# Kernel optimization log

Measured on AMD Instinct MI355X. Metric: run time of the kernel, lower is better.

The kernel has to match this reference:

```python
"""Two-layer hybrid decoder trunk (causal).

Layer 0 (even): RMSNorm -> one combined input projection whose columns are split between
  mixer A (RWKV-7 time mixing, 8 heads x 64) and mixer B (short gated conv, 8 groups x 64);
  outputs concatenated -> one output projection -> residual.
Layer 1 (odd): RMSNorm -> mixer C (S5 diagonal complex SSM, 64 groups of 16 channels, 64 complex
  states per group, ZOH, associative scan) + D skip + GLU -> residual.
Every layer: RMSNorm -> squared-ReLU MLP (4*D) -> residual; then per-layer embedding
  h += (p[i] @ W_p) * sigmoid(RMSNorm(h) @ W_g). Final RMSNorm.

Inputs: x (BATCH, SEQ, D_MODEL) f32, p (DEPTH, BATCH, SEQ, 256) f32, plus parameters.
Output: (BATCH, SEQ, D_MODEL).
"""
import math
import jax, jax.numpy as jnp
from jax import lax

D_MODEL = 1024
BATCH = 1
SEQ = 16384
DEPTH = 2

D_RWKV = D_MODEL // 2
RWKV_HEAD = 64
RWKV_HEADS = D_RWKV // RWKV_HEAD
D_CONV = D_MODEL - D_RWKV
CONV_WIDTH = 3
LORA_W = 64
LORA_A = 64
LORA_G = 128
D_IN_A = 3 * D_RWKV + LORA_W + LORA_A + LORA_G
D_IN_B = 3 * D_CONV
D_IN = D_IN_A + D_IN_B
GN_EPS = 64e-5
SSM_GROUP = 16
SSM_GROUPS = D_MODEL // SSM_GROUP
SSM_STATE = 64
SSM_CHUNK = 128
D_FF = 4 * D_MODEL
D_PLE = 256
RMS_EPS = 1e-6


def rms_norm(x, g):
    xf = x.astype(jnp.float32)
    y = xf * lax.rsqrt(jnp.mean(xf * xf, axis=-1, keepdims=True) + RMS_EPS)
    return (y * g.astype(jnp.float32)).astype(x.dtype)


def shift_prev(x, n=1):
    return jnp.pad(x, ((0, 0), (n, 0), (0, 0)))[:, :x.shape[1]]


def rwkv7_recurrence(r, w, k, v, a, b):
    bsz, _, heads, n = r.shape

    def step(s, inp):
        r_t, w_t, k_t, v_t, a_t, b_t = inp
        sa = jnp.einsum('bhij,bhj->bhi', s, a_t)
        s = s * w_t[:, :, None, :] + sa[..., :, None] * b_t[..., None, :] + v_t[..., :, None] * k_t[..., None, :]
        return s, jnp.einsum('bhij,bhj->bhi', s, r_t)

    xs = tuple(jnp.moveaxis(t, 1, 0) for t in (r, w, k, v, a, b))
    s0 = jnp.zeros((bsz, heads, n, n), jnp.float32)
    _, y = lax.scan(step, s0, xs)
    return jnp.moveaxis(y, 0, 1)


def rwkv_conv_mixer(hn, w_in, shift_mu, w0, w_lora_up, a0, a_lora_up, g_lora_up,
                    k_k, k_a, r_k, ln_w, ln_b, conv_w, w_out):
    bsz, t, _ = hn.shape
    f32 = jnp.float32
    z = hn @ w_in
    za, zb = z[..., :D_IN_A], z[..., D_IN_A:]
    za = za + shift_mu * (shift_prev(za) - za)
    r, k, v, xw, xa, xg = jnp.split(
        za, [D_RWKV, 2 * D_RWKV, 3 * D_RWKV, 3 * D_RWKV + LORA_W, 3 * D_RWKV + LORA_W + LORA_A], axis=-1)
    w_log = -jax.nn.softplus(-(w0 + jnp.tanh(xw) @ w_lora_up)) - 0.5
    decay = jnp.exp(-jnp.exp(w_log.astype(f32)))
    a = jax.nn.sigmoid(a0 + xa @ a_lora_up)
    g = jax.nn.sigmoid(xg) @ g_lora_up

    def heads(u):
        return u.reshape(bsz, t, RWKV_HEADS, RWKV_HEAD).astype(f32)

    kk = heads(k * k_k)
    kk = kk / jnp.maximum(jnp.sqrt(jnp.sum(kk * kk, axis=-1, keepdims=True)), 1e-12)
    k = k * (1.0 + (a - 1.0) * k_a)
    r_h, k_h, v_h, a_h = heads(r), heads(k), heads(v), heads(a)
    y = rwkv7_recurrence(r_h, heads(decay), k_h, v_h, -kk, kk * a_h)
    mu = jnp.mean(y, axis=-1, keepdims=True)
    var = jnp.mean(jnp.square(y - mu), axis=-1, keepdims=True)
    y = (y - mu) * lax.rsqrt(var + GN_EPS)
    y = y * ln_w.reshape(RWKV_HEADS, RWKV_HEAD).astype(f32) + ln_b.reshape(RWKV_HEADS, RWKV_HEAD).astype(f32)
    bonus = jnp.sum(r_h * k_h * r_k.astype(f32), axis=-1, keepdims=True) * v_h
    y_a = ((y + bonus).reshape(bsz, t, D_RWKV) * g.astype(f32)).astype(hn.dtype)
    b_gate, c_gate, xin = jnp.split(zb, 3, axis=-1)
    u = c_gate * xin
    conv = conv_w[0] * u + conv_w[1] * shift_prev(u, 1) + conv_w[2] * shift_prev(u, 2)
    y_b = b_gate * conv
    return jnp.concatenate([y_a, y_b], axis=-1) @ w_out


def _affine_combine(e1, e2):
    a1, b1 = e1
    a2, b2 = e2
    return a2 * a1, a2 * b1 + b2


def s5_mixer(hn, lambda_re, lambda_im, log_step, b_re, b_im, c_re, c_im, d_skip, glu_w1, glu_w2):
    bsz, t, _ = hn.shape
    f32, c64 = jnp.float32, jnp.complex64
    u = hn.astype(f32).reshape(bsz, t, SSM_GROUPS, SSM_GROUP)
    lam = lax.complex(jnp.minimum(lambda_re.astype(f32), -1e-4), lambda_im.astype(f32))
    step = jnp.exp(log_step.astype(f32))[:, None]
    lam_bar = jnp.exp(lam * step)
    b_bar = ((lam_bar - 1.0) / lam)[..., None] * lax.complex(b_re.astype(f32), b_im.astype(f32))
    c = lax.complex(c_re.astype(f32), c_im.astype(f32))
    n_chunks = t // SSM_CHUNK
    u_chunks = u.reshape(bsz, n_chunks, SSM_CHUNK, SSM_GROUPS, SSM_GROUP).transpose(1, 2, 0, 3, 4)

    def chunk_step(h_prev, u_c):
        bu = jnp.einsum('gpc,lbgc->lbgp', b_bar, u_c.astype(c64))
        a_cum, h_loc = lax.associative_scan(_affine_combine, (jnp.broadcast_to(lam_bar, bu.shape), bu), axis=0)
        states = h_loc + a_cum * h_prev[None]
        y_c = jnp.real(jnp.einsum('gcp,lbgp->lbgc', c, states))
        return states[-1], y_c

    h0 = jnp.zeros((bsz, SSM_GROUPS, SSM_STATE), c64)
    _, y = lax.scan(chunk_step, h0, u_chunks)
    y = y.transpose(2, 0, 1, 3, 4).reshape(bsz, t, SSM_GROUPS, SSM_GROUP)
    y = (y + d_skip.reshape(SSM_GROUPS, SSM_GROUP).astype(f32) * u).reshape(bsz, t, D_MODEL)
    y = jax.nn.gelu(y).astype(hn.dtype)
    return (y @ glu_w1) * jax.nn.sigmoid(y @ glu_w2)


def sqrelu_mlp(hn, ffn_up, ffn_down):
    return jnp.square(jax.nn.relu(hn @ ffn_up)) @ ffn_down


def setup_inputs(seed: int = 0) -> dict:
    key = jax.random.key(seed)
    ks = iter(jax.random.split(key, 64))

    def nrm(shape, scale):
        return jax.random.normal(next(ks), shape, jnp.float32) * scale

    def gain(n):
        return 1.0 + nrm((n,), 0.02)

    d = D_MODEL
    ratio = jnp.arange(D_RWKV, dtype=jnp.float32) / (D_RWKV - 1)
    inp = {}
    inp['x'] = nrm((BATCH, SEQ, d), 1.0)
    inp['p'] = nrm((DEPTH, BATCH, SEQ, D_PLE), 1.0)
    inp['l0_norm_mix'] = gain(d)
    inp['l0_w_in'] = nrm((d, D_IN), d ** -0.5)
    inp['l0_shift_mu'] = jax.random.uniform(next(ks), (D_IN_A,), jnp.float32)
    inp['l0_w0'] = -6.5 + 5.0 * ratio ** 0.85 + nrm((D_RWKV,), 0.1)
    inp['l0_w_lora_up'] = nrm((LORA_W, D_RWKV), 0.1 * LORA_W ** -0.5)
    inp['l0_a0'] = nrm((D_RWKV,), 0.1)
    inp['l0_a_lora_up'] = nrm((LORA_A, D_RWKV), 0.1 * LORA_A ** -0.5)
    inp['l0_g_lora_up'] = nrm((LORA_G, D_RWKV), LORA_G ** -0.5)
    inp['l0_k_k'] = 0.85 + nrm((D_RWKV,), 0.02)
    inp['l0_k_a'] = 1.0 + nrm((D_RWKV,), 0.02)
    inp['l0_r_k'] = nrm((RWKV_HEADS, RWKV_HEAD), 0.1)
    inp['l0_ln_w'] = gain(D_RWKV)
    inp['l0_ln_b'] = nrm((D_RWKV,), 0.02)
    inp['l0_conv_w'] = nrm((CONV_WIDTH, D_CONV), CONV_WIDTH ** -0.5)
    inp['l0_w_out'] = nrm((d, d), d ** -0.5)
    inp['l0_norm_ffn'] = gain(d)
    inp['l0_ffn_up'] = nrm((d, D_FF), d ** -0.5)
    inp['l0_ffn_down'] = nrm((D_FF, d), D_FF ** -0.5)
    inp['l0_norm_ple'] = gain(d)
    inp['l0_ple_gate'] = nrm((d, d), d ** -0.5)
    inp['l0_ple_proj'] = nrm((D_PLE, d), D_PLE ** -0.5)
    inp['l1_norm_mix'] = gain(d)
    inp['l1_lambda_re'] = -0.5 + nrm((SSM_GROUPS, SSM_STATE), 0.01)
    inp['l1_lambda_im'] = math.pi * jnp.arange(SSM_STATE, dtype=jnp.float32)[None, :] + nrm((SSM_GROUPS, SSM_STATE), 0.01)
    inp['l1_log_step'] = jax.random.uniform(next(ks), (SSM_GROUPS,), jnp.float32, math.log(1e-3), math.log(1e-1))
    inp['l1_b_re'] = nrm((SSM_GROUPS, SSM_STATE, SSM_GROUP), (2 * SSM_GROUP) ** -0.5)
    inp['l1_b_im'] = nrm((SSM_GROUPS, SSM_STATE, SSM_GROUP), (2 * SSM_GROUP) ** -0.5)
    inp['l1_c_re'] = nrm((SSM_GROUPS, SSM_GROUP, SSM_STATE), SSM_STATE ** -0.5)
    inp['l1_c_im'] = nrm((SSM_GROUPS, SSM_GROUP, SSM_STATE), SSM_STATE ** -0.5)
    inp['l1_d_skip'] = nrm((d,), 1.0)
    inp['l1_glu_w1'] = nrm((d, d), d ** -0.5)
    inp['l1_glu_w2'] = nrm((d, d), d ** -0.5)
    inp['l1_norm_ffn'] = gain(d)
    inp['l1_ffn_up'] = nrm((d, D_FF), d ** -0.5)
    inp['l1_ffn_down'] = nrm((D_FF, d), D_FF ** -0.5)
    inp['l1_norm_ple'] = gain(d)
    inp['l1_ple_gate'] = nrm((d, d), d ** -0.5)
    inp['l1_ple_proj'] = nrm((D_PLE, d), D_PLE ** -0.5)
    inp['norm_final'] = gain(d)
    return inp


def reference(x, p,
              l0_norm_mix, l0_w_in, l0_shift_mu, l0_w0, l0_w_lora_up, l0_a0, l0_a_lora_up, l0_g_lora_up,
              l0_k_k, l0_k_a, l0_r_k, l0_ln_w, l0_ln_b, l0_conv_w, l0_w_out,
              l0_norm_ffn, l0_ffn_up, l0_ffn_down, l0_norm_ple, l0_ple_gate, l0_ple_proj,
              l1_norm_mix, l1_lambda_re, l1_lambda_im, l1_log_step, l1_b_re, l1_b_im, l1_c_re, l1_c_im,
              l1_d_skip, l1_glu_w1, l1_glu_w2,
              l1_norm_ffn, l1_ffn_up, l1_ffn_down, l1_norm_ple, l1_ple_gate, l1_ple_proj,
              norm_final):
    mix_fns = [rwkv_conv_mixer, s5_mixer]
    mix_params = [
        (l0_w_in, l0_shift_mu, l0_w0, l0_w_lora_up, l0_a0, l0_a_lora_up, l0_g_lora_up,
         l0_k_k, l0_k_a, l0_r_k, l0_ln_w, l0_ln_b, l0_conv_w, l0_w_out),
        (l1_lambda_re, l1_lambda_im, l1_log_step, l1_b_re, l1_b_im, l1_c_re, l1_c_im,
         l1_d_skip, l1_glu_w1, l1_glu_w2),
    ]
    norm_mix = [l0_norm_mix, l1_norm_mix]
    norm_ffn = [l0_norm_ffn, l1_norm_ffn]
    ffn = [(l0_ffn_up, l0_ffn_down), (l1_ffn_up, l1_ffn_down)]
    norm_ple = [l0_norm_ple, l1_norm_ple]
    ple = [(l0_ple_gate, l0_ple_proj), (l1_ple_gate, l1_ple_proj)]

    h = x
    for i in range(DEPTH):
        h = h + mix_fns[i % 2](rms_norm(h, norm_mix[i]), *mix_params[i])
        h = h + sqrelu_mlp(rms_norm(h, norm_ffn[i]), *ffn[i])
        gate = jax.nn.sigmoid(rms_norm(h, norm_ple[i]) @ ple[i][0])
        h = h + (p[i] @ ple[i][1]) * gate
    return rms_norm(h, norm_final)
```

## Files before the change

kernel.hip:

```cpp
#include <hip/hip_runtime.h>
#include <hip/hip_cooperative_groups.h>
#include <cstdio>
#include <cstdint>
namespace pg8 {
#define PG8_LAS __attribute__((address_space(3)))
typedef unsigned short bf16_t;
typedef short bf16x8 __attribute__((ext_vector_type(8)));
typedef float f32x4 __attribute__((ext_vector_type(4)));
typedef unsigned u32x4 __attribute__((ext_vector_type(4)));
constexpr int BM = 256, BK = 64, HALF = 128, HTB = HALF * BK * 2  , STAGE_BYTES = 8 * HTB, NXCD = 8, WGM = 8;

__host__ __device__ __forceinline__ int lds_byte(int r, int c) { const int st = (r >> 4) * 2 + (c >> 5), rr = r & 15, cc = c & 31, ob = rr * 64 + cc * 2; return st * 1024 + (ob ^ (((ob >> 9) & 1) << 5)); }
__host__ __device__ __forceinline__ void stage_rc(int b, int& R, int& C) { const int st = b / 1024, sb = b % 1024, swz = sb ^ (((sb >> 9) & 1) << 5); R = (st >> 1) * 16 + swz / 64; C = (st & 1) * 32 + (swz % 64) / 2; }
__host__ __device__ __forceinline__ int perm32(int rho) { const int n = rho >> 4, i = rho & 15; return 8 * (i >> 2) + 4 * n + (i & 3); }

struct Unit { int pm, pn; };
struct Gemm { const bf16_t* A; const bf16_t* Bt; int M, N, K; };

struct StaticOrder {
    int nM, nN, nwg, G, c;
    __host__ __device__ void init(int M, int N, int G_, int c_) { nM = M / BM; nN = N / BM; nwg = nM * nN; G = G_; c = c_; }
    __host__ __device__ bool next(int i, Unit& u) const {
        const long L = (long)i * G + c; if (L >= nwg) return false;
        int wgid = (int)L; { const int q = nwg / NXCD, r = nwg % NXCD, xcd = wgid % NXCD, off = wgid / NXCD; wgid = (xcd < r ? xcd * (q + 1) : r * (q + 1) + (xcd - r) * q) + off; }
// ... 479 lines not shown
            cb[m] = *(const LAS bf16x4*)(sl + 2 * 2048 + sg_ * 128 + RW_SW(sg_, (fr & 3) * 2 + (q >> 1)) + (q & 1) * 8); \
            ck[m] = *(const LAS bf16x4*)(sl + 3 * 2048 + sg_ * 128 + RW_SW(sg_, (fr & 3) * 2 + (q >> 1)) + (q & 1) * 8); \
            cg[m] = *(const LAS f32x4*)(sl + 4 * 2048 + gs_ * 128 + RW_SW(gs_, ((16 * m + 4 * q) & 31) >> 2)); } \
        { const int s0_ = fr >> 2, s1_ = 4 + (fr >> 2), s2_ = 8 + (fr >> 2), pc_ = (fr & 3) * 2 + (q >> 1); \
        cp  = *(const LAS bf16x4*)(sl + 4 * 2048 + s0_ * 128 + RW_SW(s0_, pc_) + (q & 1) * 8); \
        cmb = *(const LAS bf16x4*)(sl + 4 * 2048 + s1_ * 128 + RW_SW(s1_, pc_) + (q & 1) * 8); \
        cmk = *(const LAS bf16x4*)(sl + 4 * 2048 + s2_ * 128 + RW_SW(s2_, pc_) + (q & 1) * 8); } \
        _Pragma("unroll") for (int jj = 0; jj < 4; ++jj) cv[jj] = *(const LAS short*)(sl + 5 * 2048 + (4 * q + jj) * 128 + RW_SW(4 * q + jj, 2 * wave + (fr >> 3)) + (fr & 7) * 2); } while (0)
                __builtin_amdgcn_s_barrier();
                RW_READ(0);
                float* yout = (float*)(ws + WS_Y) + ((size_t)h * T + (size_t)c0 * 16) * 64 + 16 * wave + fr;
                for (int c = 0; c < NCL; ++c) {
                    const bf16x4 w0 = cw[0], w1 = cw[1], w2 = cw[2], w3 = cw[3], r0 = cr[0], r1 = cr[1], r2 = cr[2], r3 = cr[3];
                    const bf16x4 b0 = cb[0], b1 = cb[1], b2 = cb[2], b3 = cb[3], k0 = ck[0], k1 = ck[1], k2 = ck[2], k3 = ck[3];
                    const bf16x4 pp_ = cp, mb_ = cmb, mk_ = cmk, vv_ = cv; const f32x4 g0 = cg[0], g1 = cg[1], g2 = cg[2], g3 = cg[3];
                    if (c + 1 < NCL) RW_READ(c + 1);
                    bf16x4 sb[4];
#pragma unroll
                    for (int m = 0; m < 4; ++m) { u32x2 t2; t2.x = pk2(ST[m][0], ST[m][1]); t2.y = pk2(ST[m][2], ST[m][3]); sb[m] = __builtin_bit_cast(bf16x4, t2); }
                    const f32x4 z4 = (f32x4){0.f, 0.f, 0.f, 0.f};
                    f32x4 ua = __builtin_amdgcn_mfma_f32_16x16x16bf16_1k(pp_, vv_, z4, 0, 0, 0);
                    f32x4 ub = __builtin_amdgcn_mfma_f32_16x16x16bf16_1k(w0, sb[0], z4, 0, 0, 0);
                    ua = __builtin_amdgcn_mfma_f32_16x16x16bf16_1k(w1, sb[1], ua, 0, 0, 0);
                    ub = __builtin_amdgcn_mfma_f32_16x16x16bf16_1k(w2, sb[2], ub, 0, 0, 0);
                    ua = __builtin_amdgcn_mfma_f32_16x16x16bf16_1k(w3, sb[3], ua, 0, 0, 0);
                    if (pass == 0) {
                        bf16x4 si[4];
#pragma unroll
                        for (int m = 0; m < 4; ++m) { u32x2 t2; t2.x = pk2(SI[m][0], SI[m][1]); t2.y = pk2(SI[m][2], SI[m][3]); si[m] = __builtin_bit_cast(bf16x4, t2); }
                        f32x4 va = __builtin_amdgcn_mfma_f32_16x16x16bf16_1k(w0, si[0], z4, 0, 0, 0);
                        f32x4 vb = __builtin_amdgcn_mfma_f32_16x16x16bf16_1k(w1, si[1], z4, 0, 0, 0);
                        va = __builtin_amdgcn_mfma_f32_16x16x16bf16_1k(w2, si[2], va, 0, 0, 0);
                        vb = __builtin_amdgcn_mfma_f32_16x16x16bf16_1k(w3, si[3], vb, 0, 0, 0);
                        const f32x4 vt = va + vb; u32x2 v2; v2.x = pk2(vt[0], vt[1]); v2.y = pk2(vt[2], vt[3]); const bf16x4 vbf = __builtin_bit_cast(bf16x4, v2);
                        SI[0] = __builtin_amdgcn_mfma_f32_16x16x16bf16_1k(b0, vbf, SI[0] * g0, 0, 0, 0);
                        SI[1] = __builtin_amdgcn_mfma_f32_16x16x16bf16_1k(b1, vbf, SI[1] * g1, 0, 0, 0);
                        SI[2] = __builtin_amdgcn_mfma_f32_16x16x16bf16_1k(b2, vbf, SI[2] * g2, 0, 0, 0);
                        SI[3] = __builtin_amdgcn_mfma_f32_16x16x16bf16_1k(b3, vbf, SI[3] * g3, 0, 0, 0);
                    }
                    f32x4 ya = z4, yb = z4;
                    if (pass == 1) {
                        ya = __builtin_amdgcn_mfma_f32_16x16x16bf16_1k(mk_, vv_, z4, 0, 0, 0);
                        yb = __builtin_amdgcn_mfma_f32_16x16x16bf16_1k(r0, sb[0], z4, 0, 0, 0);
                        ya = __builtin_amdgcn_mfma_f32_16x16x16bf16_1k(r1, sb[1], ya, 0, 0, 0);
                        yb = __builtin_amdgcn_mfma_f32_16x16x16bf16_1k(r2, sb[2], yb, 0, 0, 0);
                        ya = __builtin_amdgcn_mfma_f32_16x16x16bf16_1k(r3, sb[3], ya, 0, 0, 0);
                    }
                    ST[0] = __builtin_amdgcn_mfma_f32_16x16x16bf16_1k(k0, vv_, ST[0] * g0, 0, 0, 0);
                    ST[1] = __builtin_amdgcn_mfma_f32_16x16x16bf16_1k(k1, vv_, ST[1] * g1, 0, 0, 0);
                    ST[2] = __builtin_amdgcn_mfma_f32_16x16x16bf16_1k(k2, vv_, ST[2] * g2, 0, 0, 0);
                    ST[3] = __builtin_amdgcn_mfma_f32_16x16x16bf16_1k(k3, vv_, ST[3] * g3, 0, 0, 0);
                    const f32x4 ut = ua + ub;
                    u32x2 u2; u2.x = pk2(ut[0], ut[1]); u2.y = pk2(ut[2], ut[3]); const bf16x4 ubf = __builtin_bit_cast(bf16x4, u2);
                    ST[0] = __builtin_amdgcn_mfma_f32_16x16x16bf16_1k(b0, ubf, ST[0], 0, 0, 0);
                    ST[1] = __builtin_amdgcn_mfma_f32_16x16x16bf16_1k(b1, ubf, ST[1], 0, 0, 0);
                    ST[2] = __builtin_amdgcn_mfma_f32_16x16x16bf16_1k(b2, ubf, ST[2], 0, 0, 0);
                    ST[3] = __builtin_amdgcn_mfma_f32_16x16x16bf16_1k(b3, ubf, ST[3], 0, 0, 0);
                    if (pass == 1) {
                        ya = __builtin_amdgcn_mfma_f32_16x16x16bf16_1k(mb_, ubf, ya, 0, 0, 0);
                        const f32x4 yt = ya + yb;
#pragma unroll
                        for (int jj = 0; jj < 4; ++jj) yout[(size_t)(c * 16 + 4 * q + jj) * 64] = yt[jj];
                    }
                    __builtin_amdgcn_s_barrier();
                }
#undef RW_READ
#undef RW_SW
                if (pass == 0) {
                    float* Es = ESEG + ((size_t)h * 32 + sg) * 4096; float* Ms = MSEG + ((size_t)h * 32 + sg) * 4096;
#pragma unroll
                    for (int m = 0; m < 4; ++m)
#pragma unroll
                        for (int v = 0; v < 4; ++v) { const size_t o = (size_t)(16 * m + 4 * q + v) * 64 + 16 * wave + fr; Es[o] = ST[m][v]; Ms[o] = SI[m][v]; }
                }
            }
        }
}

__global__ void __launch_bounds__(NWAVES * 64, 2) mega_fwd(Args a) {
    extern __shared__ __attribute__((aligned(16))) unsigned char lds_raw[];
    LAS unsigned char* lds = (LAS unsigned char*)lds_raw;
    cg::grid_group grid = cg::this_grid();
    const int G = gridDim.x, bid = blockIdx.x;
    volatile LAS unsigned* xst = (volatile LAS unsigned*)(lds + 131072);
    if (threadIdx.x < 2) xst[threadIdx.x] = 0u;
    __syncthreads();
    XcdBarrier xbar = xcd_barrier_post((unsigned*)(((KArgs)__builtin_amdgcn_kernarg_segment_ptr())->ws + WS_BAR), xst);
#define GSYNC() xcd_barrier(xbar)
#define GSYNC_CG() do { asm volatile("s_waitcnt vmcnt(0)" ::: "memory"); __syncthreads(); if (threadIdx.x == 0) __builtin_amdgcn_fence(__ATOMIC_RELEASE, "agent"); grid.sync(); __builtin_amdgcn_fence(__ATOMIC_ACQUIRE, "agent"); asm volatile("s_waitcnt vmcnt(0)" ::: "memory"); } while (0)

    {
        PHASE_ARGS
        LAS float* scr = (LAS float*)(lds + wave * 16384);
        constexpr int I_IN = 16 * (DIN / 32), I_SQ = 16 * 32, I_UP = 16 * 128, I_DN = 64 * 32, I_PR = 4 * 32;
        constexpr int NITEMS = I_IN + I_SQ + I_UP + I_DN + I_SQ + I_PR + 2 * I_SQ + I_UP + I_DN + I_SQ + I_PR;
        for (int it = gw; it < NITEMS; it += NGW) {
            int r = it;
            if (r < I_IN) { tr_item(ka->in[3], D, DIN, (bf16*)(ws + W_IN), 0, ka->in[2], scr, r, lane); continue; } r -= I_IN;
            if (r < I_SQ) { tr_item(ka->in[16], D, D, (bf16*)(ws + W_OUT), 0, nullptr, scr, r, lane); continue; } r -= I_SQ;
            if (r < I_UP) { tr_item(ka->in[18], D, FF, (bf16*)(ws + W_UP0), 0, ka->in[17], scr, r, lane); continue; } r -= I_UP;
            if (r < I_DN) { tr_item(ka->in[19], FF, D, (bf16*)(ws + W_DN0), 0, nullptr, scr, r, lane); continue; } r -= I_DN;
            if (r < I_SQ) { tr_item(ka->in[21], D, D, (bf16*)(ws + W_G0), 0, ka->in[20], scr, r, lane); continue; } r -= I_SQ;
            if (r < I_PR) { tr_item(ka->in[22], 256, D, (bf16*)(ws + W_P0), 0, nullptr, scr, r, lane); continue; } r -= I_PR;
            if (r < I_SQ) { tr_item(ka->in[32], D, D, (bf16*)(ws + W_GLU), 1, nullptr, scr, r, lane); continue; } r -= I_SQ;
            if (r < I_SQ) { tr_item(ka->in[33], D, D, (bf16*)(ws + W_GLU), 2, nullptr, scr, r, lane); continue; } r -= I_SQ;
            if (r < I_UP) { tr_item(ka->in[35], D, FF, (bf16*)(ws + W_UP1), 0, ka->in[34], scr, r, lane); continue; } r -= I_UP;
            if (r < I_DN) { tr_item(ka->in[36], FF, D, (bf16*)(ws + W_DN1), 0, nullptr, scr, r, lane); continue; } r -= I_DN;
            if (r < I_SQ) { tr_item(ka->in[38], D, D, (bf16*)(ws + W_G1), 0, ka->in[37], scr, r, lane); continue; } r -= I_SQ;
            tr_item(ka->in[39], 256, D, (bf16*)(ws + W_P1), 0, nullptr, scr, r, lane);
        }
        {
            bf16* WL = (bf16*)(ws + W_LORA); const float* wl = ka->in[6]; const float* al = ka->in[8]; const float* gl = ka->in[9];
            for (int i = bid * 512 + tid; i < 1536 * 256; i += G * 512) {
                const int n = i >> 8, k = i & 255; float v = 0.f;
                if (n < 512) { if (k < 64) v = wl[k * 512 + n]; }
                else if (n < 1024) { if (k >= 64 && k < 128) v = al[(k - 64) * 512 + (n - 512)]; }
                else { if (k >= 128) v = gl[(k - 128) * 512 + (n - 1024)]; }
                WL[i] = (bf16)(pk2(v, 0.f) & 0xffffu);
            }
        }
        for (int m = gw; m < T; m += NGW) {
            const f32x4* xr = (const f32x4*)(ka->in[0] + (size_t)m * D) + lane; f32x4 v[4]; float s = 0.f;
#pragma unroll
            for (int j = 0; j < 4; ++j) { v[j] = xr[64 * j]; s += (v[j][0] * v[j][0] + v[j][1] * v[j][1]) + (v[j][2] * v[j][2] + v[j][3] * v[j][3]); }
            s = wave_sum(s);
            u32x2* o8 = (u32x2*)(B1 + (size_t)m * D) + lane;
#pragma unroll
            for (int j = 0; j < 4; ++j) { u32x2 w; w.x = pk2(v[j][0], v[j][1]); w.y = pk2(v[j][2], v[j][3]); o8[64 * j] = w; }
            if (lane < 16) STA[(size_t)m * 32 + lane] = lane == 0 ? s : 0.f;
        }
        {
            const f32x4* ps = (const f32x4*)ka->in[1]; u32x2* pd = (u32x2*)PBF;
            for (int i = bid * 512 + tid; i < 2 * T * 256 / 4; i += G * 512) { const f32x4 v = ps[i]; u32x2 w; w.x = pk2(v[0], v[1]); w.y = pk2(v[2], v[3]); pd[i] = w; }
        }
        for (int i = bid * 512 + tid; i < 4096; i += G * 512) {
            const int g = i >> 6;
            const float step = expf(ka->in[26][g]); const float lre = fminf(ka->in[24][i], -1e-4f), lim = ka->in[25][i];
            const float x = lre * step, ang = lim * step; float sn, cs; sincosf(ang, &sn, &cs);
            const float er = expf(x); const float lbr = er * cs, lbi = er * sn;
            const float sh = sinf(0.5f * ang); const float nr = expm1f(x) * cs - 2.f * sh * sh, ni = lbi;
            const float d = lre * lre + lim * lim; const float qr = (nr * lre + ni * lim) / d, qi = (ni * lre - nr * lim) / d;
            LB[i] = (f32x2){lbr, lbi};
            float pr = lbr, pi = lbi;
#pragma unroll
            for (int q = 0; q < 7; ++q) { const float tr = pr * pr - pi * pi, ti = 2.f * pr * pi; pr = tr; pi = ti; }
            LBL[i] = (f32x2){pr, pi};
            for (int c = 0; c < 16; ++c) { const float br = ka->in[27][(size_t)i * 16 + c], bi = ka->in[28][(size_t)i * 16 + c]; BB[(size_t)i * 16 + c] = (f32x2){qr * br - qi * bi, qr * bi + qi * br}; }
        }
    }
    GSYNC_CG();

    {
        PHASE_ARGS
        pg8::Gemm g{B1, (const bf16*)(ws + W_IN), T, DIN, D}; pg8::StaticOrder S; S.init(T, DIN, G, bid);
        pg8::EpiB<0, 16> E{Rb, Xb, ZB, STA, nullptr, nullptr, 0};
        pg8::gemm_phase<pg8::EpiB<0, 16>, pg8::StaticOrder, true, true>(lds, g, S, E);
    }
    GSYNC();

    {
        PHASE_ARGS
        const float* mu = ka->in[4]; const float* cw = ka->in[15];
        for (int t = gw; t < T; t += NGW) {
            {
                const u32x2 x0 = *((const u32x2*)(Xb + (size_t)t * 256) + lane);
                u32x2 x1 = (u32x2){0u, 0u}; if (t > 0) x1 = *((const u32x2*)(Xb + (size_t)(t - 1) * 256) + lane);
                const f32x4 m4 = *((const f32x4*)(mu + 1536) + lane);
// ... 133 lines not shown
                for (int s2 = 0; s2 < 16; ++s2) { const float mk_ = MAK[fr * 16 + s2];
#pragma unroll
                    for (int e = 0; e < 4; ++e) p4[e] += mk_ * TM[s2 * 16 + 4 * q + e]; }
#pragma unroll
                for (int e = 0; e < 4; ++e) { const int t = 4 * q + e; Eb[bo + (size_t)(t >> 2) * 64 + (t & 3) * 16 + fr] = (bf16)(pk2(p4[e], 0.f) & 0xffffu); }
            }
        }
    }
    GSYNC();

    { PHASE_ARGS rwkv_seg_pass<0>(lds, ws, dob, bid, G, tid); }
    GSYNC();
    { PHASE_ARGS rwkv_seg_pass<1>(lds, ws, dob, bid, G, tid); }
    GSYNC();

    {
        PHASE_ARGS
        const float* lnw = ka->in[13]; const float* lnb = ka->in[14];
        float lw[8], lb[8];
#pragma unroll
        for (int e = 0; e < 8; ++e) { const int ch = 8 * lane + e; lw[e] = lnw[ch]; lb[e] = lnb[ch]; }
        const float* YRp = (const float*)(ws + WS_Y);
        for (int t = gw; t < T; t += NGW) {
            const f32x4 ya = *(const f32x4*)(YRp + hm8(t, lane)), yb = *(const f32x4*)(YRp + hm8(t, lane) + 4);
            float y[8] = {ya[0], ya[1], ya[2], ya[3], yb[0], yb[1], yb[2], yb[3]};
            float vs[8], gv[8];
            unpack8(*(const u32x4*)(VSb + hm8(t, lane)), vs);
            unpack8(*((const u32x4*)(Gb + (size_t)t * 512) + lane), gv);
            float s = 0.f;
#pragma unroll
            for (int e = 0; e < 8; ++e) s += y[e];
            const float mean = sum8(s) * (1.f / 64.f); float qv = 0.f;
#pragma unroll
            for (int e = 0; e < 8; ++e) { y[e] -= mean; qv += y[e] * y[e]; }
            const float rstd = rsqrtf(sum8(qv) * (1.f / 64.f) + 64e-5f);
            const float bon = BON[(size_t)t * 8 + (lane >> 3)];
            float o[8];
#pragma unroll
            for (int e = 0; e < 8; ++e) o[e] = (y[e] * rstd * lw[e] + lb[e] + bon * vs[e]) * gv[e];
            *((u32x4*)(B2 + (size_t)t * D) + lane) = pack8(o);
        }
    }
    GSYNC();

    {
        PHASE_ARGS
        pg8::Gemm g{B2, (const bf16*)(ws + W_OUT), T, D, D}; pg8::StaticOrder S; S.init(T, D, G, bid);
        pg8::EpiRes<0> E{ka->in[0], ka->out, B1, nullptr, STB, nullptr};
        pg8::gemm_phase<pg8::EpiRes<0>, pg8::StaticOrder, true, true>(lds, g, S, E);
    }
    GSYNC();
    {
        PHASE_ARGS
        pg8::Gemm g{B1, (const bf16*)(ws + W_UP0), T, FF, D}; pg8::StaticOrder S; S.init(T, FF, G, bid);
        pg8::EpiB<2, 16> E{HID, nullptr, nullptr, STB, nullptr, nullptr, FF};
        pg8::gemm_phase<pg8::EpiB<2, 16>, pg8::StaticOrder, true, true>(lds, g, S, E);
    }
    GSYNC();
    {
        PHASE_ARGS
        pg8::Gemm g{HID, (const bf16*)(ws + W_DN0), T, D, FF}; pg8::StaticOrder S; S.init(T, D, G, bid);
        pg8::EpiRes<0> E{ka->out, ka->out, B1, nullptr, STA, nullptr};
        pg8::gemm_phase<pg8::EpiRes<0>, pg8::StaticOrder, true, true>(lds, g, S, E);
    }
    GSYNC();
    {
        PHASE_ARGS
        pg8::Gemm g{PBF, (const bf16*)(ws + W_P0), T, D, 256}; pg8::StaticOrder S; S.init(T, D, G, bid);
        pg8::EpiB<3, 16> E{PP, nullptr, nullptr, nullptr, nullptr, nullptr, D};
        pg8::gemm_phase<pg8::EpiB<3, 16>, pg8::StaticOrder, true, true>(lds, g, S, E);
    }
    GSYNC();
    {
        PHASE_ARGS
        pg8::Gemm g{B1, (const bf16*)(ws + W_G0), T, D, D}; pg8::StaticOrder S; S.init(T, D, G, bid);
        pg8::EpiRes<1> E{ka->out, ka->out, B2, STA, STB, PP};
        pg8::gemm_phase<pg8::EpiRes<1>, pg8::StaticOrder, true, true>(lds, g, S, E);
    }
    GSYNC();

#pragma unroll 1
    for (int pass = 0; pass < 2; ++pass) {
        PHASE_ARGS
        LAS float* UT = (LAS float*)(lds + wave * 12800);
        LAS bf16* HS = (LAS bf16*)(lds + wave * 12800 + 8192);
        const float* gm = ka->in[23]; const float* dsk = ka->in[31];
        for (int u = gw; u < 8192; u += NGW) {
            const int ck = u >> 6, g = u & 63, t0 = ck * 128;
#pragma unroll
            for (int q = 0; q < 2; ++q) {
                const int tk = lane + 64 * q, t = t0 + tk;
                const f32x4* sp = (const f32x4*)(STB + (size_t)t * 32); const f32x4 s0 = sp[0], s1 = sp[1], s2 = sp[2], s3 = sp[3];
                const float ssq = ((s0[0] + s0[1]) + (s0[2] + s0[3])) + ((s1[0] + s1[1]) + (s1[2] + s1[3])) + ((s2[0] + s2[1]) + (s2[2] + s2[3])) + ((s3[0] + s3[1]) + (s3[2] + s3[3]));
                const float rs = rsqrtf(ssq * (1.f / 1024.f) + 1e-6f);
                float f0[8], f1[8]; unpack8(*(const u32x4*)(B2 + (size_t)t * D + 16 * g), f0); unpack8(*(const u32x4*)(B2 + (size_t)t * D + 16 * g + 8), f1);
                const f32x4 g0 = *(const f32x4*)(gm + 16 * g), g1 = *(const f32x4*)(gm + 16 * g + 4), g2 = *(const f32x4*)(gm + 16 * g + 8), g3 = *(const f32x4*)(gm + 16 * g + 12);
                LAS f32x4* ud = (LAS f32x4*)(UT + tk * 16);
                ud[0] = (f32x4){f0[0] * rs * g0[0], f0[1] * rs * g0[1], f0[2] * rs * g0[2], f0[3] * rs * g0[3]};
                ud[1] = (f32x4){f0[4] * rs * g1[0], f0[5] * rs * g1[1], f0[6] * rs * g1[2], f0[7] * rs * g1[3]};
                ud[2] = (f32x4){f1[0] * rs * g2[0], f1[1] * rs * g2[1], f1[2] * rs * g2[2], f1[3] * rs * g2[3]};
                ud[3] = (f32x4){f1[4] * rs * g3[0], f1[5] * rs * g3[1], f1[6] * rs * g3[2], f1[7] * rs * g3[3]};
            }
            f32x2 bb[16];
#pragma unroll
            for (int c = 0; c < 16; ++c) bb[c] = BB[((size_t)g * 64 + lane) * 16 + c];
            const f32x2 lam = LB[g * 64 + lane];
            f32x2 hst = (f32x2){0.f, 0.f};
            if (pass == 0) {
#pragma unroll 4
                for (int tk = 0; tk < 128; ++tk) {
                    const LAS f32x4* up = (const LAS f32x4*)(UT + tk * 16); f32x2 bu = (f32x2){0.f, 0.f};
#pragma unroll
                    for (int c4 = 0; c4 < 4; ++c4) { const f32x4 uu = up[c4];
#pragma unroll
                        for (int e = 0; e < 4; ++e) bu += bb[4 * c4 + e] * uu[e]; }
                    const float nr = lam[0] * hst[0] - lam[1] * hst[1] + bu[0], ni = lam[0] * hst[1] + lam[1] * hst[0] + bu[1];
                    hst = (f32x2){nr, ni};
                }
                EST[((size_t)ck * 64 + g) * 64 + lane] = hst;
            } else {
                const f32x2 lL = LBL[g * 64 + lane];
                for (int c2 = 0; c2 < ck; c2 += 16) {
                    f32x2 eb[16];
#pragma unroll
                    for (int i = 0; i < 16; ++i) eb[i] = (c2 + i < ck) ? EST[((size_t)(c2 + i) * 64 + g) * 64 + lane] : (f32x2){0.f, 0.f};
#pragma unroll
                    for (int i = 0; i < 16; ++i) if (c2 + i < ck) { const float nr = lL[0] * hst[0] - lL[1] * hst[1] + eb[i][0], ni = lL[0] * hst[1] + lL[1] * hst[0] + eb[i][1]; hst = (f32x2){nr, ni}; }
                }
                bf16x8 cf[4];
                {
                    const int ch = lane & 15, qd = lane >> 4;
#pragma unroll
                    for (int ks = 0; ks < 4; ++ks) {
                        const float* src = (ks < 2 ? ka->in[29] : ka->in[30]) + ((size_t)g * 16 + ch) * 64 + (ks & 1) * 32 + qd * 8;
                        const f32x4 x0 = *(const f32x4*)src, x1 = *(const f32x4*)(src + 4); const float sg = ks < 2 ? 1.f : -1.f;
                        u32x4 w; w.x = pk2(sg * x0[0], sg * x0[1]); w.y = pk2(sg * x0[2], sg * x0[3]); w.z = pk2(sg * x1[0], sg * x1[1]); w.w = pk2(sg * x1[2], sg * x1[3]);
                        cf[ks] = __builtin_bit_cast(bf16x8, w);
                    }
                }
                const float dk = dsk[16 * g + (lane & 15)];
                for (int tg = 0; tg < 8; ++tg) {
#pragma unroll 4
                    for (int tl = 0; tl < 16; ++tl) {
                        const int tk = tg * 16 + tl;
                        const LAS f32x4* up = (const LAS f32x4*)(UT + tk * 16); f32x2 bu = (f32x2){0.f, 0.f};
#pragma unroll
                        for (int c4 = 0; c4 < 4; ++c4) { const f32x4 uu = up[c4];
#pragma unroll
                            for (int e = 0; e < 4; ++e) bu += bb[4 * c4 + e] * uu[e]; }
                        const float nr = lam[0] * hst[0] - lam[1] * hst[1] + bu[0], ni = lam[0] * hst[1] + lam[1] * hst[0] + bu[1];
                        hst = (f32x2){nr, ni};
                        const unsigned hw = pk2(nr, ni);
                        HS[tl * 136 + lane] = (bf16)(hw & 0xffffu); HS[tl * 136 + 64 + lane] = (bf16)(hw >> 16);
                    }
                    f32x4 acc = (f32x4){0.f, 0.f, 0.f, 0.f};
#pragma unroll
                    for (int ks = 0; ks < 4; ++ks) { const bf16x8 af = *(const LAS bf16x8*)(HS + (lane & 15) * 136 + ks * 32 + (lane >> 4) * 8);
                        acc = __builtin_amdgcn_mfma_f32_16x16x32_bf16(af, cf[ks], acc, 0, 0, 0); }
#pragma unroll
                    for (int j = 0; j < 4; ++j) { const int tk = tg * 16 + (lane >> 4) * 4 + j; const float uv = UT[tk * 16 + (lane & 15)];
                        const float y = gelu_tanh(acc[j] + dk * uv);
                        YG[(size_t)(t0 + tk) * D + 16 * g + (lane & 15)] = (bf16)(pk2(y, 0.f) & 0xffffu); }
                }
            }
        }
        GSYNC();
    }

    {
        PHASE_ARGS
        pg8::Gemm g{YG, (const bf16*)(ws + W_GLU), T, 2048, D}; pg8::StaticOrder S; S.init(T, 2048, G, bid);
        pg8::EpiRes<2> E{ka->out, ka->out, B1, nullptr, STA, nullptr};
        pg8::gemm_phase<pg8::EpiRes<2>, pg8::StaticOrder, true, true>(lds, g, S, E);
    }
    GSYNC();
    {
        PHASE_ARGS
        pg8::Gemm g{B1, (const bf16*)(ws + W_UP1), T, FF, D}; pg8::StaticOrder S; S.init(T, FF, G, bid);
        pg8::EpiB<2, 32> E{HID, nullptr, nullptr, STA, nullptr, nullptr, FF};
        pg8::gemm_phase<pg8::EpiB<2, 32>, pg8::StaticOrder, true, true>(lds, g, S, E);
    }
    GSYNC();
    {
        PHASE_ARGS
        pg8::Gemm g{HID, (const bf16*)(ws + W_DN1), T, D, FF}; pg8::StaticOrder S; S.init(T, D, G, bid);
        pg8::EpiRes<0> E{ka->out, ka->out, B1, nullptr, STB, nullptr};
        pg8::gemm_phase<pg8::EpiRes<0>, pg8::StaticOrder, true, true>(lds, g, S, E);
    }
    GSYNC();
    {
        PHASE_ARGS
        pg8::Gemm g{PBF + (size_t)T * 256, (const bf16*)(ws + W_P1), T, D, 256}; pg8::StaticOrder S; S.init(T, D, G, bid);
        pg8::EpiB<3, 16> E{PP, nullptr, nullptr, nullptr, nullptr, nullptr, D};
        pg8::gemm_phase<pg8::EpiB<3, 16>, pg8::StaticOrder, true, true>(lds, g, S, E);
    }
    GSYNC();
    {
        PHASE_ARGS
        pg8::Gemm g{B1, (const bf16*)(ws + W_G1), T, D, D}; pg8::StaticOrder S; S.init(T, D, G, bid);
        pg8::EpiRes<1> E{ka->out, ka->out, nullptr, STB, STA, PP};
        pg8::gemm_phase<pg8::EpiRes<1>, pg8::StaticOrder, true, true>(lds, g, S, E);
    }
    GSYNC();
    {
        PHASE_ARGS
        const float* gf = ka->in[40];
        for (int m = gw; m < T; m += NGW) {
            const f32x4* sp = (const f32x4*)(STA + (size_t)m * 32); const f32x4 s0 = sp[0], s1 = sp[1], s2 = sp[2], s3 = sp[3];
            const float ssq = ((s0[0] + s0[1]) + (s0[2] + s0[3])) + ((s1[0] + s1[1]) + (s1[2] + s1[3])) + ((s2[0] + s2[1]) + (s2[2] + s2[3])) + ((s3[0] + s3[1]) + (s3[2] + s3[3]));
            const float rs = rsqrtf(ssq * (1.f / 1024.f) + 1e-6f);
            f32x4* xr = (f32x4*)(ka->out + (size_t)m * D) + lane;
#pragma unroll
            for (int j = 0; j < 4; ++j) { const f32x4 v = xr[64 * j]; const f32x4 gg = *((const f32x4*)gf + lane + 64 * j); xr[64 * j] = v * rs * gg; }
        }
    }
#undef GSYNC
}

extern "C" void kernel_launch(void* const* d_in, const int* in_sizes, int n_in, void* d_out, int out_size, void* d_ws, size_t ws_size, hipStream_t stream) {
    static int grid = 0;
    if (grid == 0) {
        if (n_in != 41 || out_size != T * D || ws_size < WS_END) { fprintf(stderr, "kernel_launch: unexpected shapes (n_in %d, out %d, ws %zu)\n", n_in, out_size, ws_size); grid = -1; return; }
        int dev = 0, cus = 0, per_cu = 0;
        hipGetDevice(&dev); hipDeviceGetAttribute(&cus, hipDeviceAttributeMultiprocessorCount, dev);
        if (hipFuncSetAttribute((const void*)mega_fwd, hipFuncAttributeMaxDynamicSharedMemorySize, LDS_BYTES) != hipSuccess) { fprintf(stderr, "kernel_launch: hipFuncSetAttribute failed\n"); grid = -1; return; }
        if (hipOccupancyMaxActiveBlocksPerMultiprocessor(&per_cu, (const void*)mega_fwd, NWAVES * 64, LDS_BYTES) != hipSuccess || per_cu < 1) { fprintf(stderr, "kernel_launch: occupancy query says %d\n", per_cu); per_cu = 1; }
        (void)hipGetLastError();
        grid = cus;
    }
    if (grid < 0) return;
    if (hipMemsetAsync((char*)d_ws + WS_BAR, 0, 16384, stream) != hipSuccess) { fprintf(stderr, "kernel_launch: memset failed\n"); return; }
    Args a{};
    for (int i = 0; i < 41; ++i) a.in[i] = (const float*)d_in[i];
    a.out = (float*)d_out; a.ws = (unsigned char*)d_ws;
    void* params[] = {&a};
    hipError_t e = hipLaunchCooperativeKernel((const void*)mega_fwd, dim3(grid), dim3(NWAVES * 64), params, LDS_BYTES, stream);
    if (e != hipSuccess) fprintf(stderr, "kernel_launch: cooperative launch failed: %s (grid %d)\n", hipGetErrorString(e), grid);
}
```

Baseline: 1.699 ms.

## Compute S5 input projection B·u with bf16 MFMA instead of scalar FMAs

Inside the S5 chunked scan, the per-timestep complex input term B·u was a 16-wide scalar FMA loop per lane. It is now computed for 16 timesteps at once with bf16 16x16x16 MFMAs over real and imaginary B parts, staged through LDS, before the serial recurrence. The normalized input tile is stored as bf16 instead of f32, and the two passes now share one code path. This lowers precision of u and B to bf16, changes the LDS layout per wave, and moves the barrier scratch slot to the end of LDS.

After: 1.600 ms. 1.06x faster.

```diff
diff --git a/kernel.hip b/kernel.hip
--- a/kernel.hip
+++ b/kernel.hip
@@ -585,7 +585,7 @@
     LAS unsigned char* lds = (LAS unsigned char*)lds_raw;
     cg::grid_group grid = cg::this_grid();
     const int G = gridDim.x, bid = blockIdx.x;
-    volatile LAS unsigned* xst = (volatile LAS unsigned*)(lds + 131072);
+    volatile LAS unsigned* xst = (volatile LAS unsigned*)(lds + LDS_BYTES - 16);
     if (threadIdx.x < 2) xst[threadIdx.x] = 0u;
     __syncthreads();
     XcdBarrier xbar = xcd_barrier_post((unsigned*)(((KArgs)__builtin_amdgcn_kernarg_segment_ptr())->ws + WS_BAR), xst);
@@ -885,43 +885,37 @@
 #pragma unroll 1
     for (int pass = 0; pass < 2; ++pass) {
         PHASE_ARGS
-        LAS float* UT = (LAS float*)(lds + wave * 12800);
-        LAS bf16* HS = (LAS bf16*)(lds + wave * 12800 + 8192);
+        LAS bf16* UTb = (LAS bf16*)(lds + wave * 16896);
+        LAS bf16* HS = (LAS bf16*)(lds + wave * 16896 + 4096);
+        LAS float* BUL = (LAS float*)(lds + wave * 16896 + 8448);
         const float* gm = ka->in[23]; const float* dsk = ka->in[31];
+        const int fr = lane & 15, q = lane >> 4;
         for (int u = gw; u < 8192; u += NGW) {
             const int ck = u >> 6, g = u & 63, t0 = ck * 128;
 #pragma unroll
-            for (int q = 0; q < 2; ++q) {
-                const int tk = lane + 64 * q, t = t0 + tk;
+            for (int qq = 0; qq < 2; ++qq) {
+                const int tk = lane + 64 * qq, t = t0 + tk;
                 const f32x4* sp = (const f32x4*)(STB + (size_t)t * 32); const f32x4 s0 = sp[0], s1 = sp[1], s2 = sp[2], s3 = sp[3];
                 const float ssq = ((s0[0] + s0[1]) + (s0[2] + s0[3])) + ((s1[0] + s1[1]) + (s1[2] + s1[3])) + ((s2[0] + s2[1]) + (s2[2] + s2[3])) + ((s3[0] + s3[1]) + (s3[2] + s3[3]));
                 const float rs = rsqrtf(ssq * (1.f / 1024.f) + 1e-6f);
                 float f0[8], f1[8]; unpack8(*(const u32x4*)(B2 + (size_t)t * D + 16 * g), f0); unpack8(*(const u32x4*)(B2 + (size_t)t * D + 16 * g + 8), f1);
                 const f32x4 g0 = *(const f32x4*)(gm + 16 * g), g1 = *(const f32x4*)(gm + 16 * g + 4), g2 = *(const f32x4*)(gm + 16 * g + 8), g3 = *(const f32x4*)(gm + 16 * g + 12);
-                LAS f32x4* ud = (LAS f32x4*)(UT + tk * 16);
-                ud[0] = (f32x4){f0[0] * rs * g0[0], f0[1] * rs * g0[1], f0[2] * rs * g0[2], f0[3] * rs * g0[3]};
-                ud[1] = (f32x4){f0[4] * rs * g1[0], f0[5] * rs * g1[1], f0[6] * rs * g1[2], f0[7] * rs * g1[3]};
-                ud[2] = (f32x4){f1[0] * rs * g2[0], f1[1] * rs * g2[1], f1[2] * rs * g2[2], f1[3] * rs * g2[3]};
-                ud[3] = (f32x4){f1[4] * rs * g3[0], f1[5] * rs * g3[1], f1[6] * rs * g3[2], f1[7] * rs * g3[3]};
-            }
-            f32x2 bb[16];
-#pragma unroll
-            for (int c = 0; c < 16; ++c) bb[c] = BB[((size_t)g * 64 + lane) * 16 + c];
+                float o0[8] = {f0[0] * rs * g0[0], f0[1] * rs * g0[1], f0[2] * rs * g0[2], f0[3] * rs * g0[3], f0[4] * rs * g1[0], f0[5] * rs * g1[1], f0[6] * rs * g1[2], f0[7] * rs * g1[3]};
+                float o1[8] = {f1[0] * rs * g2[0], f1[1] * rs * g2[1], f1[2] * rs * g2[2], f1[3] * rs * g2[3], f1[4] * rs * g3[0], f1[5] * rs * g3[1], f1[6] * rs * g3[2], f1[7] * rs * g3[3]};
+                LAS u32x4* ud = (LAS u32x4*)(UTb + tk * 16); ud[0] = pack8(o0); ud[1] = pack8(o1);
+            }
+            bf16x4 bre[4], bim[4];
+#pragma unroll
+            for (int i = 0; i < 4; ++i) {
+                const float* bp = (const float*)(BB + ((size_t)g * 64 + 16 * i + fr) * 16 + 4 * q);
+                const f32x4 x0 = *(const f32x4*)bp, x1 = *(const f32x4*)(bp + 4);
+                u32x2 wr_, wi_; wr_.x = pk2(x0[0], x0[2]); wr_.y = pk2(x1[0], x1[2]); wi_.x = pk2(x0[1], x0[3]); wi_.y = pk2(x1[1], x1[3]);
+                bre[i] = __builtin_bit_cast(bf16x4, wr_); bim[i] = __builtin_bit_cast(bf16x4, wi_);
+            }
             const f32x2 lam = LB[g * 64 + lane];
             f32x2 hst = (f32x2){0.f, 0.f};
-            if (pass == 0) {
-#pragma unroll 4
-                for (int tk = 0; tk < 128; ++tk) {
-                    const LAS f32x4* up = (const LAS f32x4*)(UT + tk * 16); f32x2 bu = (f32x2){0.f, 0.f};
-#pragma unroll
-                    for (int c4 = 0; c4 < 4; ++c4) { const f32x4 uu = up[c4];
-#pragma unroll
-                        for (int e = 0; e < 4; ++e) bu += bb[4 * c4 + e] * uu[e]; }
-                    const float nr = lam[0] * hst[0] - lam[1] * hst[1] + bu[0], ni = lam[0] * hst[1] + lam[1] * hst[0] + bu[1];
-                    hst = (f32x2){nr, ni};
-                }
-                EST[((size_t)ck * 64 + g) * 64 + lane] = hst;
-            } else {
+            bf16x8 cf[4]; float dk = 0.f;
+            if (pass == 1) {
                 const f32x2 lL = LBL[g * 64 + lane];
                 for (int c2 = 0; c2 < ck; c2 += 16) {
                     f32x2 eb[16];
@@ -930,42 +924,43 @@
 #pragma unroll
                     for (int i = 0; i < 16; ++i) if (c2 + i < ck) { const float nr = lL[0] * hst[0] - lL[1] * hst[1] + eb[i][0], ni = lL[0] * hst[1] + lL[1] * hst[0] + eb[i][1]; hst = (f32x2){nr, ni}; }
                 }
-                bf16x8 cf[4];
-                {
-                    const int ch = lane & 15, qd = lane >> 4;
-#pragma unroll
-                    for (int ks = 0; ks < 4; ++ks) {
-                        const float* src = (ks < 2 ? ka->in[29] : ka->in[30]) + ((size_t)g * 16 + ch) * 64 + (ks & 1) * 32 + qd * 8;
-                        const f32x4 x0 = *(const f32x4*)src, x1 = *(const f32x4*)(src + 4); const float sg = ks < 2 ? 1.f : -1.f;
-                        u32x4 w; w.x = pk2(sg * x0[0], sg * x0[1]); w.y = pk2(sg * x0[2], sg * x0[3]); w.z = pk2(sg * x1[0], sg * x1[1]); w.w = pk2(sg * x1[2], sg * x1[3]);
-                        cf[ks] = __builtin_bit_cast(bf16x8, w);
-                    }
-                }
-                const float dk = dsk[16 * g + (lane & 15)];
-                for (int tg = 0; tg < 8; ++tg) {
-#pragma unroll 4
-                    for (int tl = 0; tl < 16; ++tl) {
-                        const int tk = tg * 16 + tl;
-                        const LAS f32x4* up = (const LAS f32x4*)(UT + tk * 16); f32x2 bu = (f32x2){0.f, 0.f};
-#pragma unroll
-                        for (int c4 = 0; c4 < 4; ++c4) { const f32x4 uu = up[c4];
-#pragma unroll
-                            for (int e = 0; e < 4; ++e) bu += bb[4 * c4 + e] * uu[e]; }
-                        const float nr = lam[0] * hst[0] - lam[1] * hst[1] + bu[0], ni = lam[0] * hst[1] + lam[1] * hst[0] + bu[1];
-                        hst = (f32x2){nr, ni};
-                        const unsigned hw = pk2(nr, ni);
-                        HS[tl * 136 + lane] = (bf16)(hw & 0xffffu); HS[tl * 136 + 64 + lane] = (bf16)(hw >> 16);
-                    }
-                    f32x4 acc = (f32x4){0.f, 0.f, 0.f, 0.f};
-#pragma unroll
-                    for (int ks = 0; ks < 4; ++ks) { const bf16x8 af = *(const LAS bf16x8*)(HS + (lane & 15) * 136 + ks * 32 + (lane >> 4) * 8);
-                        acc = __builtin_amdgcn_mfma_f32_16x16x32_bf16(af, cf[ks], acc, 0, 0, 0); }
-#pragma unroll
-                    for (int j = 0; j < 4; ++j) { const int tk = tg * 16 + (lane >> 4) * 4 + j; const float uv = UT[tk * 16 + (lane & 15)];
+#pragma unroll
+                for (int ks = 0; ks < 4; ++ks) {
+                    const float* src = (ks < 2 ? ka->in[29] : ka->in[30]) + ((size_t)g * 16 + fr) * 64 + (ks & 1) * 32 + q * 8;
+                    const f32x4 x0 = *(const f32x4*)src, x1 = *(const f32x4*)(src + 4); const float sg = ks < 2 ? 1.f : -1.f;
+                    u32x4 w; w.x = pk2(sg * x0[0], sg * x0[1]); w.y = pk2(sg * x0[2], sg * x0[3]); w.z = pk2(sg * x1[0], sg * x1[1]); w.w = pk2(sg * x1[2], sg * x1[3]);
+                    cf[ks] = __builtin_bit_cast(bf16x8, w);
+                }
+                dk = dsk[16 * g + fr];
+            }
+            for (int tg = 0; tg < 8; ++tg) {
+                const bf16x4 af = *(const LAS bf16x4*)(UTb + (16 * tg + fr) * 16 + 4 * q);
+                const f32x4 z4 = (f32x4){0.f, 0.f, 0.f, 0.f};
+#pragma unroll
+                for (int i = 0; i < 4; ++i) {
+                    const f32x4 dr = __builtin_amdgcn_mfma_f32_16x16x16bf16_1k(af, bre[i], z4, 0, 0, 0), di = __builtin_amdgcn_mfma_f32_16x16x16bf16_1k(af, bim[i], z4, 0, 0, 0);
+#pragma unroll
+                    for (int v = 0; v < 4; ++v) { BUL[(4 * q + v) * 132 + 16 * i + fr] = dr[v]; BUL[(4 * q + v) * 132 + 64 + 16 * i + fr] = di[v]; }
+                }
+#pragma unroll
+                for (int tl = 0; tl < 16; ++tl) {
+                    const float br = BUL[tl * 132 + lane], bi = BUL[tl * 132 + 64 + lane];
+                    const float nr = lam[0] * hst[0] - lam[1] * hst[1] + br, ni = lam[0] * hst[1] + lam[1] * hst[0] + bi;
+                    hst = (f32x2){nr, ni};
+                    if (pass == 1) { const unsigned hw = pk2(nr, ni); HS[tl * 136 + lane] = (bf16)(hw & 0xffffu); HS[tl * 136 + 64 + lane] = (bf16)(hw >> 16); }
+                }
+                if (pass == 1) {
+                    f32x4 acc = z4;
+#pragma unroll
+                    for (int ks = 0; ks < 4; ++ks) { const bf16x8 hf = *(const LAS bf16x8*)(HS + fr * 136 + ks * 32 + q * 8);
+                        acc = __builtin_amdgcn_mfma_f32_16x16x32_bf16(hf, cf[ks], acc, 0, 0, 0); }
+#pragma unroll
+                    for (int j = 0; j < 4; ++j) { const int tk = tg * 16 + q * 4 + j; const float uv = bflo((unsigned)UTb[tk * 16 + fr]);
                         const float y = gelu_tanh(acc[j] + dk * uv);
-                        YG[(size_t)(t0 + tk) * D + 16 * g + (lane & 15)] = (bf16)(pk2(y, 0.f) & 0xffffu); }
-                }
-            }
+                        YG[(size_t)(t0 + tk) * D + 16 * g + fr] = (bf16)(pk2(y, 0.f) & 0xffffu); }
+                }
+            }
+            if (pass == 0) EST[((size_t)ck * 64 + g) * 64 + lane] = hst;
         }
         GSYNC();
     }
```
